# Optimization experiments

Measured on AMD Instinct MI355X. Metric: run time of the kernel, lower is better.

Reference implementation:

```python
import math
import jax, jax.numpy as jnp
from jax import lax
import numpy as np

D_MODEL = 1024
BATCH = 2
SEQ = 16384
DEPTH = 2

CTX_LEN = 256
GRID_W = 64
EPS = 1e-6
HEAD_DIM = 64
ATTN_Q_HEADS = 8
ATTN_KV_HEADS = 2
ATTN_GROUP = ATTN_Q_HEADS // ATTN_KV_HEADS
ATTN_Q_DIM = ATTN_Q_HEADS * HEAD_DIM
ATTN_KV_DIM = ATTN_KV_HEADS * HEAD_DIM
WINDOW = 128
BLOCK = 128
ROPE_BASE = 10000.0
GDN_HEADS = 4
GDN_DK = 128
GDN_DV = 128
GDN_QK_DIM = GDN_HEADS * GDN_DK
GDN_V_DIM = GDN_HEADS * GDN_DV
GDN_CONV = 3
CHUNK = 64
HY_SPLITS = (ATTN_Q_DIM, ATTN_KV_DIM, ATTN_KV_DIM, 2 * GDN_QK_DIM + GDN_V_DIM, GDN_V_DIM, 2 * GDN_HEADS, 2 * GDN_HEADS)
HY_IN = sum(HY_SPLITS)
MIX_WIDTH = ATTN_Q_DIM + GDN_V_DIM
SC_CONV = 3
FFN_HIDDEN = -(-8 * D_MODEL // (3 * 256)) * 256


def rms_norm(x, g):
    xf = x.astype(jnp.float32)
    y = xf * lax.rsqrt(jnp.mean(xf * xf, axis=-1, keepdims=True) + EPS)
    return (y * g.astype(jnp.float32)).astype(x.dtype)


def l2_normalize(x):
    return x * lax.rsqrt(jnp.sum(x * x, axis=-1, keepdims=True) + EPS)


def modulate(h, shift, scale):
    return h * (1 + scale) + shift


def ada_params(cond, w, b):
    return jnp.split(jax.nn.silu(cond) @ w + b, 6, axis=-1)


def centred_depthwise_conv(x, w):
    pad = w.shape[0] // 2
    return lax.conv_general_dilated(x, w[:, None, :].astype(x.dtype), window_strides=(1,), padding=[(pad, pad)],
                                    dimension_numbers=('NWC', 'WIO', 'NWC'), feature_group_count=x.shape[-1])


def axial_rope(length):
    rows = length // GRID_W
    row = jnp.broadcast_to(jnp.arange(rows)[:, None], (rows, GRID_W)).reshape(length).astype(jnp.float32)
    col = jnp.broadcast_to(jnp.arange(GRID_W)[None, :], (rows, GRID_W)).reshape(length).astype(jnp.float32)
    n_freq = HEAD_DIM // 4
    inv_freq = ROPE_BASE ** (-jnp.arange(n_freq, dtype=jnp.float32) / n_freq)
    ang = jnp.concatenate([row[:, None] * inv_freq, col[:, None] * inv_freq], axis=-1)
    return jnp.cos(ang), jnp.sin(ang)


def apply_rope(x, cos, sin):
    half = HEAD_DIM // 2
    xf = x.astype(jnp.float32)
    x1, x2 = xf[..., :half], xf[..., half:]
    cs, sn = cos[None, :, None, :], sin[None, :, None, :]
    return jnp.concatenate([x1 * cs - x2 * sn, x2 * cs + x1 * sn], axis=-1).astype(x.dtype)


def windowed_attention(q, k, v, k_ctx, v_ctx, sink_logit):
    B, L = q.shape[:2]
    n_blocks = L // BLOCK
    span = BLOCK + 2 * WINDOW
    scale = HEAD_DIM ** -0.5
    pad = ((0, 0), (WINDOW, WINDOW), (0, 0), (0, 0))
    kp, vp = jnp.pad(k, pad), jnp.pad(v, pad)
    rel = jnp.arange(span)[None, :] - WINDOW - jnp.arange(BLOCK)[:, None]
    in_band = jnp.abs(rel) <= WINDOW
    s_sink = jnp.broadcast_to(sink_logit[None, :, :, None, None], (B, ATTN_KV_HEADS, ATTN_GROUP, BLOCK, 1))

    def one_block(blk):
        start = blk * BLOCK
        qb = lax.dynamic_slice_in_dim(q, start, BLOCK, axis=1)
        kb = lax.dynamic_slice_in_dim(kp, start, span, axis=1)
        vb = lax.dynamic_slice_in_dim(vp, start, span, axis=1)
        key_pos = start - WINDOW + jnp.arange(span)
        valid = in_band & ((key_pos >= 0) & (key_pos < L))[None, :]
        s_loc = jnp.einsum('bnkgd,bmkd->bkgnm', qb, kb).astype(jnp.float32) * scale
        s_loc = jnp.where(valid, s_loc, -jnp.inf)
        s_ctx = jnp.einsum('bnkgd,bckd->bkgnc', qb, k_ctx).astype(jnp.float32) * scale
        p = jax.nn.softmax(jnp.concatenate([s_loc, s_ctx, s_sink], axis=-1), axis=-1).astype(v.dtype)
        return (jnp.einsum('bkgnm,bmkd->bnkgd', p[..., :span], vb)
                + jnp.einsum('bkgnc,bckd->bnkgd', p[..., span:-1], v_ctx))

    out = lax.map(one_block, jnp.arange(n_blocks))
    return jnp.moveaxis(out, 0, 1).reshape(B, L, ATTN_Q_DIM)


def context_attention(q_ctx, k_ctx, v_ctx, sink_logit):
    B, Lc = q_ctx.shape[:2]
    s = jnp.einsum('bnkgd,bckd->bkgnc', q_ctx, k_ctx).astype(jnp.float32) * HEAD_DIM ** -0.5
    s_sink = jnp.broadcast_to(sink_logit[None, :, :, None, None], s.shape[:-1] + (1,))
    p = jax.nn.softmax(jnp.concatenate([s, s_sink], axis=-1), axis=-1).astype(v_ctx.dtype)
    return jnp.einsum('bkgnc,bckd->bnkgd', p[..., :-1], v_ctx).reshape(B, Lc, ATTN_Q_DIM)


def gated_delta_chunked(q, k, v, g, beta, state0):
    B, H, L, dk = q.shape
    dv = v.shape[-1]
    n = L // CHUNK
    q = q.reshape(B, H, n, CHUNK, dk)
    k = k.reshape(B, H, n, CHUNK, dk)
    v = v.reshape(B, H, n, CHUNK, dv)
    g = jnp.cumsum(g.reshape(B, H, n, CHUNK), axis=-1)
    beta = beta.reshape(B, H, n, CHUNK)
    row = jnp.arange(CHUNK)[:, None]
    col = jnp.arange(CHUNK)[None, :]
    decay = jnp.exp(jnp.where(row >= col, g[..., :, None] - g[..., None, :], -jnp.inf))
    k_beta = k * beta[..., None]
    strict = jnp.where(row > col, jnp.einsum('bhncd,bhnsd->bhncs', k_beta, k) * decay, 0.0)
    eye = jnp.broadcast_to(jnp.eye(CHUNK, dtype=q.dtype), strict.shape)
    t_mat = lax.linalg.triangular_solve(eye + strict, eye, left_side=True, lower=True, unit_diagonal=True)
    u = jnp.einsum('bhncs,bhnse->bhnce', t_mat, v * beta[..., None])
    w = jnp.einsum('bhncs,bhnsd->bhncd', t_mat, k_beta * jnp.exp(g)[..., None])
    qk = jnp.einsum('bhncd,bhnsd->bhncs', q, k) * decay
    q_g = q * jnp.exp(g)[..., None]
    g_last = g[..., -1]
    k_tail = k * jnp.exp(g_last[..., None] - g)[..., None]

    def step(S, xs):
        u_c, w_c, qk_c, qg_c, kt_c, gl_c = xs
        v_new = u_c - jnp.einsum('bhcd,bhde->bhce', w_c, S)
        o_c = jnp.einsum('bhcd,bhde->bhce', qg_c, S) + jnp.einsum('bhcs,bhse->bhce', qk_c, v_new)
        S = S * jnp.exp(gl_c)[..., None, None] + jnp.einsum('bhcd,bhce->bhde', kt_c, v_new)
        return S, o_c

    xs = tuple(jnp.moveaxis(t, 2, 0) for t in (u, w, qk, q_g, k_tail, g_last))
    S, o = lax.scan(step, state0, xs)
    return jnp.moveaxis(o, 0, 2).reshape(B, H, L, dv), S


def gdn_prepare(qkv, a_proj, b_proj, conv_w, a_log, dt_bias):
    B, L, _ = qkv.shape
    qkv = jax.nn.silu(centred_depthwise_conv(qkv, conv_w)).astype(jnp.float32)
    q, k, v = jnp.split(qkv, [GDN_QK_DIM, 2 * GDN_QK_DIM], axis=-1)
    q = l2_normalize(q.reshape(B, L, GDN_HEADS, GDN_DK).transpose(0, 2, 1, 3)) * GDN_DK ** -0.5
    k = l2_normalize(k.reshape(B, L, GDN_HEADS, GDN_DK).transpose(0, 2, 1, 3))
    v = v.reshape(B, L, GDN_HEADS, GDN_DV).transpose(0, 2, 1, 3)
    a = a_proj.astype(jnp.float32).reshape(B, L, 2, GDN_HEADS)
    b = b_proj.astype(jnp.float32).reshape(B, L, 2, GDN_HEADS)
    g = -jnp.exp(a_log.astype(jnp.float32)) * jax.nn.softplus(a + dt_bias.astype(jnp.float32))
    beta = jax.nn.sigmoid(b)
    return q, k, v, g.transpose(2, 0, 3, 1), beta.transpose(2, 0, 3, 1)


def bidirectional_gdn(lat, ctx):
    q, k, v, g, beta = lat
    qc, kc, vc, gc, bc = ctx
    zero = jnp.zeros((q.shape[0], GDN_HEADS, GDN_DK, GDN_DV), jnp.float32)
    rev = lambda t: jnp.flip(t, axis=2)
    oc_f, s_f = gated_delta_chunked(qc, kc, vc, gc[0], bc[0], zero)
    o_f, _ = gated_delta_chunked(q, k, v, g[0], beta[0], s_f)
    oc_b, s_b = gated_delta_chunked(rev(qc), rev(kc), rev(vc), rev(gc[1]), rev(bc[1]), zero)
    o_b, _ = gated_delta_chunked(rev(q), rev(k), rev(v), rev(g[1]), rev(beta[1]), s_b)
    return o_f + rev(o_b), oc_f + rev(oc_b)


def gdn_output(o, z, norm_g):
    B, H, L, dv = o.shape
    o = rms_norm(o.transpose(0, 2, 1, 3), norm_g)
    gate = jax.nn.silu(z.astype(jnp.float32)).reshape(B, L, H, dv)
    return (o * gate).reshape(B, L, H * dv).astype(z.dtype)


def split_hybrid(p):
    idx = np.cumsum(HY_SPLITS)[:-1].tolist()
    return jnp.split(p, idx, axis=-1)


def attn_gdn_mixer(h, hc, w_in, w_out, sink, conv_w, a_log, dt_bias, norm_g, ctx_needed):
    B, L, _ = h.shape
    Lc = hc.shape[1]
    q, k, v, qkv, z, a, b = split_hybrid(h @ w_in)
    qc, kc, vc, qkv_c, z_c, a_c, b_c = split_hybrid(hc @ w_in)
    cos, sin = axial_rope(L)
    q = apply_rope(q.reshape(B, L, ATTN_Q_HEADS, HEAD_DIM), cos, sin).reshape(B, L, ATTN_KV_HEADS, ATTN_GROUP, HEAD_DIM)
    k = apply_rope(k.reshape(B, L, ATTN_KV_HEADS, HEAD_DIM), cos, sin)
    v = v.reshape(B, L, ATTN_KV_HEADS, HEAD_DIM)
    kc = kc.reshape(B, Lc, ATTN_KV_HEADS, HEAD_DIM)
    vc = vc.reshape(B, Lc, ATTN_KV_HEADS, HEAD_DIM)
    sink_logit = sink.reshape(ATTN_KV_HEADS, ATTN_GROUP).astype(jnp.float32)
    attn_out = windowed_attention(q, k, v, kc, vc, sink_logit)
    o, oc = bidirectional_gdn(gdn_prepare(qkv, a, b, conv_w, a_log, dt_bias),
                              gdn_prepare(qkv_c, a_c, b_c, conv_w, a_log, dt_bias))
    y = jnp.concatenate([attn_out, gdn_output(o, z, norm_g)], axis=-1) @ w_out
    if not ctx_needed:
        return y, None
    attn_c = context_attention(qc.reshape(B, Lc, ATTN_KV_HEADS, ATTN_GROUP, HEAD_DIM), kc, vc, sink_logit)
    yc = jnp.concatenate([attn_c, gdn_output(oc, z_c, norm_g)], axis=-1) @ w_out
    return y, yc


def short_conv_mixer(h, w_in, conv_w, w_out):
    b_gate, c_gate, u = jnp.split(h @ w_in, 3, axis=-1)
    return (b_gate * centred_depthwise_conv(c_gate * u, conv_w)) @ w_out


def swiglu(h, w_gate, w_up, w_down):
    return (jax.nn.silu(h @ w_gate) * (h @ w_up)) @ w_down


def setup_inputs(seed: int = 0) -> dict:
    key = jax.random.key(seed)
    ks = jax.random.split(key, 24)
    f32 = jnp.float32
    d = D_MODEL
    n_even = (DEPTH + 1) // 2
    n_odd = DEPTH // 2
    normal = lambda k, shape, s: jax.random.normal(k, shape, f32) * s
    gain = lambda k, shape: 1.0 + 0.02 * jax.random.normal(k, shape, f32)
    dt = jnp.exp(jax.random.uniform(ks[15], (n_even, 2, GDN_HEADS), f32, math.log(1e-3), math.log(1e-1)))
    return {
        'x': normal(ks[0], (BATCH, SEQ, d), 1.0),
        'c': normal(ks[1], (BATCH, d), 1.0),
        'ctx': normal(ks[2], (BATCH, CTX_LEN, d), 1.0),
        'c_ctx': normal(ks[3], (d,), 1.0),
        'ada_w': normal(ks[4], (DEPTH, d, 6 * d), 0.5 * d ** -0.5),
        'ada_b': normal(ks[5], (DEPTH, 6 * d), 0.01),
        'pre_mix_g': gain(ks[6], (DEPTH, d)),
        'post_mix_g': gain(ks[7], (DEPTH, d)),
# ... rest of the reference not shown
```

## Files before the change

### kernel.hip

```cpp
#include <hip/hip_runtime.h>
#include <hip/hip_cooperative_groups.h>
#include <cstdio>
#include <cstdint>
namespace cg = cooperative_groups;

__device__ __forceinline__ int tidx() { int t = (int)threadIdx.x; asm volatile("" : "+v"(t)); return t & 511; }
namespace pg8 {
#define PG8_LAS __attribute__((address_space(3)))
typedef unsigned short bf16_t;
typedef short bf16x8 __attribute__((ext_vector_type(8)));
typedef float f32x4 __attribute__((ext_vector_type(4)));
typedef unsigned u32x4 __attribute__((ext_vector_type(4)));
constexpr int BM = 256, BK = 64, HALF = 128, HTB = HALF * BK * 2  , STAGE_BYTES = 8 * HTB, NXCD = 8, WGM = 8;

__host__ __device__ __forceinline__ int lds_byte(int r, int c) { const int st = (r >> 4) * 2 + (c >> 5), rr = r & 15, cc = c & 31, ob = rr * 64 + cc * 2; return st * 1024 + (ob ^ (((ob >> 9) & 1) << 5)); }
__host__ __device__ __forceinline__ void stage_rc(int b, int& R, int& C) { const int st = b / 1024, sb = b % 1024, swz = sb ^ (((sb >> 9) & 1) << 5); R = (st >> 1) * 16 + swz / 64; C = (st & 1) * 32 + (swz % 64) / 2; }
__host__ __device__ __forceinline__ int perm32(int rho) { const int n = rho >> 4, i = rho & 15; return 8 * (i >> 2) + 4 * n + (i & 3); }

struct Unit { int pm, pn; };
struct Gemm { const bf16_t* A; const bf16_t* Bt; int M, N, K; };

struct StaticOrder {
    int nM, nN, nwg, G, c;
    __host__ __device__ void init(int M, int N, int G_, int c_) { nM = M / BM; nN = N / BM; nwg = nM * nN; G = G_; c = c_; }
// ... 93 lines not shown
            PG8_BAR; PG8_WAIT_L(0); PG8_MMA(0, 1, At, B1); PG8_BAR;
            PG8_LDA(At, 1, 1); PG8_STAGE(PG8_SA(1, 0), a3, voffA);
            PG8_BAR; PG8_WAIT_L(0); PG8_MMA(1, 0, At, B0); PG8_BAR; PG8_SCHED;
            PG8_STAGE(PG8_SB(1, 1), b3 + hstep, voffB);
            PG8_WAIT_V(6); PG8_BAR; PG8_MMA(1, 1, At, B1); PG8_BAR;
            }
        }
        if constexpr (ALIGN_EPI) { if (wr == 0) PG8_BAR; }
        if constexpr (!Epi::AFTER_DRAIN) { E(acc, cur, wr, wc, fr, fq); S.done(cur); }
        if (!has_next) break;
#pragma unroll
        for (int a = 0; a < 2; ++a)
#pragma unroll
            for (int b = 0; b < 2; ++b)
#pragma unroll
                for (int m = 0; m < 4; ++m)
#pragma unroll
                    for (int n = 0; n < 2; ++n) acc[a][b][m][n] = (f32x4){0.f, 0.f, 0.f, 0.f};
        cur = nxt; cA = nA; cB = nB; ++ui;
        if constexpr (ALIGN_EPI) { if (wr == 1) PG8_BAR; }
    }
    PG8_WAIT_V(0);
    if constexpr (!ALIGN_EPI) { if (wr == 0) PG8_BAR; }
    PG8_BAR;
    if constexpr (Epi::AFTER_DRAIN) { E.fused(acc, cur, wr, wc, fr, fq, lds, wid, lane); S.done(cur); }
#undef PG8_SA
#undef PG8_SB
#undef PG8_STAGE
#undef PG8_LDA
#undef PG8_LDB
#undef PG8_MMA
#undef PG8_WAIT_V
#undef PG8_WAIT_L
#undef PG8_BAR
#undef PG8_SCHED
}
}

using pg8::bf16_t; using pg8::bf16x8; using pg8::f32x4; using pg8::u32x4;
typedef unsigned u32x2 __attribute__((ext_vector_type(2)));
#define DI __device__ __forceinline__
#define LAS __attribute__((address_space(3)))
constexpr int DM = 1024, SEQL = 16384, NB = 2, NLAT = NB * SEQL, CTXL = 256, NCTX = NB * CTXL, MROWS = NLAT + NCTX;
constexpr int FF = 2816, NPROJ = 2816, PG_LD = 1536, ATT_LD = 768, HYIN = 2832;
constexpr size_t OUT_ATT = (size_t)40 << 20;
constexpr int NCHUNK = MROWS / 64;
constexpr int NREC = NCHUNK * 4 * 2;
constexpr int REC_BYTES = 73728, REC_W = 0, REC_QG = 16384, REC_KTT = 32768, REC_QK = 49152, REC_UT = 57344;
constexpr int REC_IN_WS = 3640;
constexpr float EPS = 1e-6f;
constexpr int LDS_BYTES = 163840;
constexpr size_t MiB = 1u << 20;
constexpr size_t OFF_MOD = 1 * MiB, OFF_ROPE = OFF_MOD + 512 * 1024, OFF_EGL = OFF_ROPE + 256 * 1024, OFF_AB = 2 * MiB, OFF_SSQ = 5 * MiB, OFF_WT = 8 * MiB;
constexpr size_t OFF_H = 58 * MiB, OFF_Z = 124 * MiB, OFF_QN = 157 * MiB, OFF_KN = 190 * MiB, OFF_VN = 223 * MiB, OFF_BIG = 256 * MiB, OFF_Y = 124 * MiB, OFF_O = 190 * MiB, OFF_X16 = 190 * MiB;
constexpr size_t WS_NEED = 512 * MiB;
constexpr size_t OFF_PROG = OFF_EGL + 32 * 1024;
constexpr size_t WT_IN = 0, WT_OUT = WT_IN + (size_t)2816 * 1024, WT_GU0 = WT_OUT + (size_t)1024 * 1024, WT_DN0 = WT_GU0 + (size_t)5632 * 1024, WT_SCIN = WT_DN0 + (size_t)1024 * 2816,
                 WT_SCOUT = WT_SCIN + (size_t)3072 * 1024, WT_GU1 = WT_SCOUT + (size_t)1024 * 1024, WT_DN1 = WT_GU1 + (size_t)5632 * 1024, WT_END = WT_DN1 + (size_t)1024 * 2816;

struct Args {
    const float* x; const float* c; const float* ctx; const float* c_ctx; const float* ada_w; const float* ada_b; const float* pre_mix_g; const float* post_mix_g; const float* pre_ffn_g; const float* post_ffn_g;
    const float* hy_w_in; const float* hy_w_out; const float* attn_sink; const float* gdn_conv_w; const float* gdn_a_log; const float* gdn_dt_bias; const float* gdn_norm_g;
    const float* sc_w_in; const float* sc_conv_w; const float* sc_w_out; const float* ffn_w_gate; const float* ffn_w_up; const float* ffn_w_down;
    float* out; unsigned char* ws; int ph_lo, ph_hi;
};

DI unsigned f2bf(float f) { unsigned u = __float_as_uint(f); return (u + 0x7fffu + ((u >> 16) & 1u)) >> 16; }
typedef float f32x2_t __attribute__((ext_vector_type(2)));
typedef __bf16 bf16x2_t __attribute__((ext_vector_type(2)));
DI unsigned pk2(float lo, float hi) { f32x2_t v = {lo, hi}; bf16x2_t b = __builtin_convertvector(v, bf16x2_t); return __builtin_bit_cast(unsigned, b); }
DI float bflo(unsigned u) { return __uint_as_float(u << 16); }
DI float bfhi(unsigned u) { return __uint_as_float(u & 0xffff0000u); }
DI float bf1(bf16_t h) { return __uint_as_float(((unsigned)h) << 16); }
DI float wave_sum(float v) {
#pragma unroll
    for (int o = 32; o; o >>= 1) v += __shfl_xor(v, o);
    return v;
}
DI float siluf(float x) { return x * __builtin_amdgcn_rcpf(1.f + __expf(-x)); }
DI f32x4 mfma16(bf16x8 a, bf16x8 b, f32x4 c) { return __builtin_amdgcn_mfma_f32_16x16x32_bf16(a, b, c, 0, 0, 0); }
DI bf16x8 pack2(f32x4 a, f32x4 b) { u32x4 p; p.x = pk2(a[0], a[1]); p.y = pk2(a[2], a[3]); p.z = pk2(b[0], b[1]); p.w = pk2(b[2], b[3]); return __builtin_bit_cast(bf16x8, p); }
DI bf16x8 ldf16(const char* p) { return *(const bf16x8*)p; }
DI bf16x8 ldf8x2(const char* p) { u32x2 lo = *(const u32x2*)p; u32x2 hi = *(const u32x2*)(p + 32); u32x4 v; v.x = lo.x; v.y = lo.y; v.z = hi.x; v.w = hi.y; return __builtin_bit_cast(bf16x8, v); }
DI void unpack8(u32x4 v, float (&f)[8]) { f[0] = bflo(v.x); f[1] = bfhi(v.x); f[2] = bflo(v.y); f[3] = bfhi(v.y); f[4] = bflo(v.z); f[5] = bfhi(v.z); f[6] = bflo(v.w); f[7] = bfhi(v.w); }
DI u32x4 pack8(const float (&f)[8]) { u32x4 v; v.x = pk2(f[0], f[1]); v.y = pk2(f[2], f[3]); v.z = pk2(f[4], f[5]); v.w = pk2(f[6], f[7]); return v; }

DI unsigned char* rec_ptr(const Args& a, int r) { return r < REC_IN_WS ? a.ws + OFF_BIG + (size_t)r * REC_BYTES : (unsigned char*)a.out + (size_t)(r - REC_IN_WS) * REC_BYTES; }

struct EpiProj {
    static constexpr bool PERM = true, AFTER_DRAIN = false;
    bf16_t* AT; bf16_t* P; bf16_t* Z;
    DI void operator()(const f32x4 (&acc)[2][2][4][2], const pg8::Unit& u, int wr, int wc, int fr, int fq) const {
        const int row0 = u.pm * 256 + wr * 64 + fr; bf16_t* base; int ld, colt;
        if (u.pn < 3) { base = AT; ld = ATT_LD; colt = u.pn * 256; } else if (u.pn < 9) { base = P; ld = PG_LD; colt = (u.pn - 3) * 256; } else { base = Z; ld = 512; colt = (u.pn - 9) * 256; }
        const int col0 = colt + wc * 32 + 8 * fq;
#pragma unroll
        for (int ai = 0; ai < 2; ++ai)
#pragma unroll
            for (int m = 0; m < 4; ++m) { bf16_t* rowp = base + (size_t)(row0 + ai * 128 + m * 16) * ld + col0;
#pragma unroll
                for (int bj = 0; bj < 2; ++bj) { const f32x4 v0 = acc[ai][bj][m][0], v1 = acc[ai][bj][m][1]; u32x4 w;
                    w.x = pg8::cvt_pk_bf16(v0[0], v0[1]); w.y = pg8::cvt_pk_bf16(v0[2], v0[3]); w.z = pg8::cvt_pk_bf16(v1[0], v1[1]); w.w = pg8::cvt_pk_bf16(v1[2], v1[3]);
                    *(u32x4*)(rowp + bj * 128) = w; } }
    }
};
struct EpiAct {
    static constexpr bool PERM = true, AFTER_DRAIN = false;
// ... 317 lines not shown
              for (int kt = 0; kt < 4; ++kt) { const bf16x8 k0 = ldf16(kp + kt * 16 * 144), k1 = ldf16(kp + kt * 16 * 144 + 64);
#pragma unroll
                  for (int j = 0; j < 2; ++j) { f32x4 z = {0.f, 0.f, 0.f, 0.f}; z = mfma16(k0, Qf[j][0], z); sc[j][kt] = mfma16(k1, Qf[j][1], z); } } }
            const int kbase = q0 - 128 + kk * 64;
            const bool need_mask = pass == 0 && (kk == 0 || kk == 4 || kbase < 0 || kbase + 64 > SEQL);
            if (need_mask) {
#pragma unroll
                for (int j = 0; j < 2; ++j) { const int qi = qi0 + j * 16;
#pragma unroll
                    for (int kt = 0; kt < 4; ++kt)
#pragma unroll
                        for (int r = 0; r < 4; ++r) { const int k = kbase + kt * 16 + fq * 4 + r; const bool v = k >= 0 && k < SEQL && (qi - k) <= 128 && (k - qi) <= 128; sc[j][kt][r] = v ? sc[j][kt][r] : -1e30f; } }
            }
            bf16x8 Pb[2][2];
#pragma unroll
            for (int j = 0; j < 2; ++j) {
                float mx = m_run[j];
#pragma unroll
                for (int kt = 0; kt < 4; ++kt) mx = fmaxf(fmaxf(mx, fmaxf(sc[j][kt][0], sc[j][kt][1])), fmaxf(sc[j][kt][2], sc[j][kt][3]));
                mx = fmaxf(mx, __shfl_xor(mx, 16)); mx = fmaxf(mx, __shfl_xor(mx, 32));
                const float alpha = __builtin_amdgcn_exp2f(m_run[j] - mx); m_run[j] = mx;
                float ps = 0.f;
#pragma unroll
                for (int kt = 0; kt < 4; ++kt)
#pragma unroll
                    for (int r = 0; r < 4; ++r) { const float pv = __builtin_amdgcn_exp2f(sc[j][kt][r] - mx); sc[j][kt][r] = pv; ps += pv; }
                l_run[j] = l_run[j] * alpha + ps;
                Pb[j][0] = pack2(sc[j][0], sc[j][1]); Pb[j][1] = pack2(sc[j][2], sc[j][3]);
#pragma unroll
                for (int dt = 0; dt < 4; ++dt) O[j][dt] = O[j][dt] * alpha;
            }
            { const char* vp = smem + AT_VT + fr * AT_VT_STRIDE + (kk * 64 + fq * 8) * 2;
#pragma unroll
              for (int dt = 0; dt < 4; ++dt)
#pragma unroll
                  for (int kp = 0; kp < 2; ++kp) { const bf16x8 vf = ldf16(vp + dt * 16 * AT_VT_STRIDE + kp * 64);
                      O[0][dt] = mfma16(vf, Pb[0][kp], O[0][dt]); O[1][dt] = mfma16(vf, Pb[1][kp], O[1][dt]); } }
        }
        __syncthreads();
    }
#pragma unroll
    for (int j = 0; j < 2; ++j) {
        float l = l_run[j]; l += __shfl_xor(l, 16); l += __shfl_xor(l, 32);
        const float inv = 1.f / l;
        bf16_t* op = MIX + ((size_t)b * SEQL + qi0 + j * 16) * DM + hq * 64 + fq * 4;
#pragma unroll
        for (int dt = 0; dt < 4; ++dt) { u32x2 w; w.x = pk2(O[j][dt][0] * inv, O[j][dt][1] * inv); w.y = pk2(O[j][dt][2] * inv, O[j][dt][3] * inv); *(u32x2*)(op + dt * 16) = w; }
    }
}
DI void phase3a(const Args& a, char* smem) { conv_rows(a); }

constexpr int PR_Q = 0, PR_K = 17408, PR_KT = 34816, PR_KB = 53248, PR_VT = 71680, PR_AS = 90112, PR_TS = 107520, PR_TB = 124928, PR_GC = 134144, PR_BETA = 134400;
DI float softplusf(float x) { return fmaxf(x, 0.f) + log1pf(expf(-fabsf(x))); }
struct PrepIn { u32x4 lq[2], lk[2], lv[2]; float av, bv; };
DI void prep_load(const Args& a, int r, PrepIn& in) {
    const int dir = r & 1, h = (r >> 1) & 3, cidx = r >> 3, base = cidx * 64;
    const int tid = tidx(), lane = tid & 63;
    const bf16_t* QN = (const bf16_t*)(a.ws + OFF_QN); const bf16_t* KN = (const bf16_t*)(a.ws + OFF_KN); const bf16_t* VN = (const bf16_t*)(a.ws + OFF_VN);
    const float* AB = (const float*)(a.ws + OFF_AB);
#pragma unroll
    for (int it = 0; it < 2; ++it) { const int idx = tid + it * 512, rr = idx & 63, q = idx >> 6; const int tok = dir ? base + 63 - rr : base + rr;
        const size_t go = (size_t)tok * 512 + h * 128 + q * 8; in.lq[it] = *(const u32x4*)(QN + go); in.lk[it] = *(const u32x4*)(KN + go); in.lv[it] = *(const u32x4*)(VN + go); }
    { const int tok = dir ? base + 63 - lane : base + lane; in.av = AB[(size_t)tok * 16 + dir * 4 + h]; in.bv = AB[(size_t)tok * 16 + 8 + dir * 4 + h]; }
}
#define LDS_BARRIER() do { asm volatile("s_waitcnt lgkmcnt(0)" ::: "memory"); __builtin_amdgcn_s_barrier(); asm volatile("" ::: "memory"); } while (0)
DI void prep_unit(const Args& a, char* smem, int r, const PrepIn& in) {
    const int dir = r & 1, h = (r >> 1) & 3, cidx = r >> 3;
    const int tid = tidx(), lane = tid & 63, wid = tid >> 6, fr = lane & 15, fq = lane >> 4;
    float* gc = (float*)(smem + PR_GC); float* beta = (float*)(smem + PR_BETA);
    int slot_;
    { int bb, st; if (cidx < 512) { bb = cidx >> 8; const int n = cidx & 255; st = 4 + (dir ? 255 - n : n); } else { bb = (cidx - 512) >> 2; const int n = (cidx - 512) & 3; st = dir ? 3 - n : n; }
      slot_ = ((bb * 4 + h) * 2 + dir) * 260 + st; }
    const int slot = slot_;
    unsigned char* rec = rec_ptr(a, slot);
    u32x4 lq[2], lk[2], lv[2];
#pragma unroll
    for (int it = 0; it < 2; ++it) { lq[it] = in.lq[it]; lk[it] = in.lk[it]; lv[it] = in.lv[it]; }
    if (wid == 0) {
        const float av = in.av, bv = in.bv;
        float gv = -expf(a.gdn_a_log[dir * 4 + h]) * softplusf(av + a.gdn_dt_bias[dir * 4 + h]);
#pragma unroll
        for (int o = 1; o < 64; o <<= 1) { const float t = __shfl_up(gv, o); if (lane >= o) gv += t; }
        gc[lane] = gv; beta[lane] = 1.f / (1.f + expf(-bv));
        if (lane == 63) ((float*)(a.ws + OFF_EGL))[slot] = expf(gv);
    }
    LDS_BARRIER();
#pragma unroll
    for (int it = 0; it < 2; ++it) {
        const int idx = tid + it * 512, rr = idx & 63, q = idx >> 6;
        const u32x4 qv = lq[it], kv = lk[it], vv = lv[it];
        *(u32x4*)(smem + PR_Q + rr * 272 + q * 16) = qv; *(u32x4*)(smem + PR_K + rr * 272 + q * 16) = kv;
        float kf[8], vf[8]; unpack8(kv, kf); unpack8(vv, vf);
        const float bt = beta[rr], be = bt * __expf(gc[rr]);
        bf16_t* kt = (bf16_t*)(smem + PR_KT) + (q * 8) * 72 + rr; bf16_t* kb = (bf16_t*)(smem + PR_KB) + (q * 8) * 72 + rr; bf16_t* vt = (bf16_t*)(smem + PR_VT) + (q * 8) * 72 + rr;
#pragma unroll
        for (int e = 0; e < 8; ++e) { kt[e * 72] = (bf16_t)f2bf(kf[e]); kb[e * 72] = (bf16_t)f2bf(kf[e] * be); vt[e * 72] = (bf16_t)f2bf(vf[e] * bt); }
    }
    LDS_BARRIER();
    float* As = (float*)(smem + PR_AS); float* Ts = (float*)(smem + PR_TS);
#pragma unroll
    for (int tt = 0; tt < 2; ++tt) {
        const int t = wid * 2 + tt, mt = t >> 2, nt = t & 3;
        f32x4 kk = {0.f, 0.f, 0.f, 0.f}, qk = {0.f, 0.f, 0.f, 0.f};
#pragma unroll
        for (int ks = 0; ks < 4; ++ks) {
            const bf16x8 am = ldf16(smem + PR_K + (mt * 16 + fr) * 272 + ks * 64 + fq * 16);
            const bf16x8 bk = ldf16(smem + PR_K + (nt * 16 + fr) * 272 + ks * 64 + fq * 16);
            const bf16x8 bq = ldf16(smem + PR_Q + (nt * 16 + fr) * 272 + ks * 64 + fq * 16);
            kk = mfma16(am, bk, kk); qk = mfma16(am, bq, qk);
        }
        const int i = nt * 16 + fr; const float gi = gc[i], bi = beta[i];
        f32x4 av; u32x2 qw; float qv[4];
#pragma unroll
        for (int j4 = 0; j4 < 4; ++j4) { const int j = mt * 16 + fq * 4 + j4; const float dg = gi - gc[j];
            const float edg = __expf(dg); av[j4] = (i > j) ? bi * kk[j4] * edg : 0.f; qv[j4] = (i >= j) ? qk[j4] * edg : 0.f; }
        *(f32x4*)(As + i * 68 + mt * 16 + fq * 4) = av;
        qw.x = pk2(qv[0], qv[1]); qw.y = pk2(qv[2], qv[3]);
        *(u32x2*)(rec + REC_QK + (i * 64 + (mt >> 1) * 32 + fq * 8 + (mt & 1) * 4) * 2) = qw;
    }
    LDS_BARRIER();
    if (wid == 0) {
        const int bI = lane >> 4, c = lane & 15; float x[16];
#pragma unroll
        for (int i = 0; i < 16; ++i) { float sacc = (i == c) ? 1.f : 0.f; const float* ar = As + (bI * 16 + i) * 68 + bI * 16;
#pragma unroll
            for (int j = 0; j < i; ++j) sacc -= ar[j] * x[j];
            x[i] = sacc; }
#pragma unroll
        for (int i = 0; i < 16; ++i) Ts[(bI * 16 + i) * 68 + bI * 16 + c] = x[i];
    }
    LDS_BARRIER();
    { float* scr = (float*)(smem + PR_TB) + wid * 16 * 17;
#pragma unroll
      for (int bI = 1; bI < 4; ++bI) {
          if (wid < bI) { const int bJ = wid; f32x4 racc = {0.f, 0.f, 0.f, 0.f};
              for (int bK = bJ; bK < bI; ++bK) {
#pragma unroll
                  for (int kk = 0; kk < 4; ++kk) { const float av = As[(bI * 16 + fr) * 68 + bK * 16 + kk * 4 + fq], bv = Ts[(bK * 16 + kk * 4 + fq) * 68 + bJ * 16 + fr];
                      racc = __builtin_amdgcn_mfma_f32_16x16x4f32(av, bv, racc, 0, 0, 0); } }
#pragma unroll
              for (int j = 0; j < 4; ++j) scr[(fq * 4 + j) * 17 + fr] = racc[j];
              asm volatile("s_waitcnt lgkmcnt(0)" ::: "memory"); __builtin_amdgcn_wave_barrier();
              f32x4 tacc = {0.f, 0.f, 0.f, 0.f};
#pragma unroll
              for (int kk = 0; kk < 4; ++kk) { const float av = Ts[(bI * 16 + fr) * 68 + bI * 16 + kk * 4 + fq], bv = scr[(kk * 4 + fq) * 17 + fr];
                  tacc = __builtin_amdgcn_mfma_f32_16x16x4f32(av, bv, tacc, 0, 0, 0); }
#pragma unroll
              for (int j = 0; j < 4; ++j) Ts[(bI * 16 + fq * 4 + j) * 68 + bJ * 16 + fr] = -tacc[j];
          }
          LDS_BARRIER();
      } }
    for (int idx = tid; idx < 2048; idx += 512) { const int i = idx >> 5, j2 = (idx & 31) * 2; const bool up = (j2 >> 4) > (i >> 4);
        *(unsigned*)(smem + PR_TB + i * 144 + j2 * 2) = up ? 0u : pk2(Ts[i * 68 + j2], Ts[i * 68 + j2 + 1]); }
    LDS_BARRIER();
#pragma unroll
    for (int tt = 0; tt < 4; ++tt) {
        const int t = wid * 4 + tt;
        { const int ct = t & 3, et = t >> 2; f32x4 acc = {0.f, 0.f, 0.f, 0.f};
#pragma unroll
          for (int ks = 0; ks < 2; ++ks) acc = mfma16(ldf16(smem + PR_TB + (ct * 16 + fr) * 144 + ks * 64 + fq * 16), ldf16(smem + PR_VT + (et * 16 + fr) * 144 + ks * 64 + fq * 16), acc);
          u32x2 w; w.x = pk2(acc[0], acc[1]); w.y = pk2(acc[2], acc[3]);
          *(u32x2*)(rec + REC_UT + ((et * 16 + fr) * 64 + ct * 16 + fq * 4) * 2) = w; }
        { const int ct = t & 3, dt = t >> 2; f32x4 acc = {0.f, 0.f, 0.f, 0.f};
#pragma unroll
          for (int ks = 0; ks < 2; ++ks) acc = mfma16(ldf16(smem + PR_KB + (dt * 16 + fr) * 144 + ks * 64 + fq * 16), ldf16(smem + PR_TB + (ct * 16 + fr) * 144 + ks * 64 + fq * 16), acc);
          u32x2 w; w.x = pk2(acc[0], acc[1]); w.y = pk2(acc[2], acc[3]);
          *(u32x2*)(rec + REC_W + ((ct * 16 + fr) * 128 + (dt >> 1) * 32 + fq * 8 + (dt & 1) * 4) * 2) = w; }
    }
    const float glast = gc[63];
    for (int idx = tid; idx < 1024; idx += 512) {
        { const int rr = idx >> 4, q = idx & 15; float f[8]; unpack8(*(const u32x4*)(smem + PR_Q + rr * 272 + q * 16), f); const float e = __expf(gc[rr]);
#pragma unroll
          for (int j = 0; j < 8; ++j) f[j] *= e;
          const int p0 = (q >> 2) * 32 + ((q >> 1) & 1) * 4; u32x2 w0, w1; w0.x = pk2(f[0], f[1]); w0.y = pk2(f[2], f[3]); w1.x = pk2(f[4], f[5]); w1.y = pk2(f[6], f[7]);
          *(u32x2*)(rec + REC_QG + (rr * 128 + p0 + ((2 * q) & 3) * 8) * 2) = w0; *(u32x2*)(rec + REC_QG + (rr * 128 + p0 + ((2 * q + 1) & 3) * 8) * 2) = w1; }
        { const int d = idx >> 3, q = idx & 7; float f[8]; unpack8(*(const u32x4*)(smem + PR_KT + d * 144 + q * 16), f);
#pragma unroll
          for (int j = 0; j < 8; ++j) f[j] *= __expf(glast - gc[q * 8 + j]);
          const int p0 = (q >> 2) * 32 + ((q >> 1) & 1) * 4; u32x2 w0, w1; w0.x = pk2(f[0], f[1]); w0.y = pk2(f[2], f[3]); w1.x = pk2(f[4], f[5]); w1.y = pk2(f[6], f[7]);
          *(u32x2*)(rec + REC_KTT + (d * 64 + p0 + ((2 * q) & 3) * 8) * 2) = w0; *(u32x2*)(rec + REC_KTT + (d * 64 + p0 + ((2 * q + 1) & 3) * 8) * 2) = w1; }
    }
    LDS_BARRIER();
}
DI void phase3b(const Args& a, char* smem) {
    const int G = (int)gridDim.x; int r = (int)blockIdx.x;
    PrepIn cur, nxt;
    if (r < NREC) prep_load(a, r, cur);
    for (; r < NREC; r += G) {
        if (r + G < NREC) prep_load(a, r + G, nxt);
        prep_unit(a, smem, r, cur);
        cur = nxt;
    }
}

constexpr int SC_W = 0, SC_QG = 18432, SC_KTT = 36864, SC_QK = 57344, SC_UT = 67584, SC_EGL = 70144, SC_BUF = 70160, SC_NP = 3712, SC_OST = 2 * 70160;
DI int scan_rec(int b, int h, int dir, int step) { return ((b * 4 + h) * 2 + dir) * 260 + step; }
#define SC_BARRIER() do { asm volatile("s_waitcnt lgkmcnt(0)" ::: "memory"); __builtin_amdgcn_s_barrier(); asm volatile("" ::: "memory"); } while (0)
DI void scan_unit(const Args& a, char* smem, int u) {
    const int sl = u & 7, chain = u >> 3, dir = chain & 1, h = (chain >> 1) & 3, b = chain >> 3, e0 = sl * 16;
    const int tid = tidx(), lane = tid & 63, wid = __builtin_amdgcn_readfirstlane(tid >> 6), fr = lane & 15, fq = lane >> 4;
    const float* EGL = (const float*)(a.ws + OFF_EGL);
    bf16_t* Ob = (bf16_t*)(a.ws + OFF_O) + (size_t)dir * NLAT * 512;
    constexpr int NSTEP = 260;
    if (wid == 0) {
        f32x4 S[8];
#pragma unroll
        for (int i = 0; i < 8; ++i) S[i] = (f32x4){0.f, 0.f, 0.f, 0.f};
        for (int step = -1; step <= NSTEP; ++step) {
            if (step >= 0 && step < NSTEP) {
                const char* buf = smem + (step & 1) * SC_BUF;
                const float egl = *(const float*)(buf + SC_EGL);
                if (sl == 0 && lane == 0) __hip_atomic_store((unsigned*)(a.ws + OFF_PROG) + chain * 16, (unsigned)step, __ATOMIC_RELAXED, __HIP_MEMORY_SCOPE_AGENT);
                const char* pw = buf + SC_W + fr * 288 + fq * 16; const char* pq = buf + SC_QG + fr * 288 + fq * 16;
                const char* pk = buf + SC_QK + fr * 160 + fq * 16; const char* pt = buf + SC_KTT + fr * 160 + fq * 16;
                bf16x8 fa[8], fb[8];
#define LD_WQ(F, ct) do { _Pragma("unroll") for (int kk = 0; kk < 4; ++kk) { F[kk] = ldf16(pw + (ct) * 16 * 288 + kk * 64); F[4 + kk] = ldf16(pq + (ct) * 16 * 288 + kk * 64); } } while (0)
#define LD_QK(F) do { _Pragma("unroll") for (int ct = 0; ct < 4; ++ct) { F[2 * ct] = ldf16(pk + ct * 16 * 160); F[2 * ct + 1] = ldf16(pk + ct * 16 * 160 + 64); } } while (0)
#define LD_KT(F, d0) do { _Pragma("unroll") for (int dd = 0; dd < 4; ++dd) { F[2 * dd] = ldf16(pt + ((d0) + dd) * 16 * 160); F[2 * dd + 1] = ldf16(pt + ((d0) + dd) * 16 * 160 + 64); } } while (0)
#define MM_WQ(F, ct) do { f32x4 acc = {0.f, 0.f, 0.f, 0.f}, accq = {0.f, 0.f, 0.f, 0.f}; \
        _Pragma("unroll") for (int kk = 0; kk < 4; ++kk) { acc = mfma16(F[kk], Sb[kk], acc); accq = mfma16(F[4 + kk], Sb[kk], accq); } \
        vn[ct][0] = bflo(uu[ct].x) - acc[0]; vn[ct][1] = bfhi(uu[ct].x) - acc[1]; vn[ct][2] = bflo(uu[ct].y) - acc[2]; vn[ct][3] = bfhi(uu[ct].y) - acc[3]; oo[ct] = accq; } while (0)
                LD_WQ(fa, 0);
                u32x2 uu[4];
#pragma unroll
                for (int ct = 0; ct < 4; ++ct) uu[ct] = *(const u32x2*)(buf + SC_UT + fr * 160 + (ct * 16 + fq * 4) * 2);
                bf16x8 Sb[4];
#pragma unroll
                for (int kk = 0; kk < 4; ++kk) Sb[kk] = pack2(S[2 * kk], S[2 * kk + 1]);
                f32x4 vn[4], oo[4];
                LD_WQ(fb, 1); __builtin_amdgcn_sched_barrier(0);
                MM_WQ(fa, 0); __builtin_amdgcn_sched_barrier(0);
                LD_WQ(fa, 2); __builtin_amdgcn_sched_barrier(0);
                MM_WQ(fb, 1); __builtin_amdgcn_sched_barrier(0);
                LD_WQ(fb, 3); __builtin_amdgcn_sched_barrier(0);
                MM_WQ(fa, 2); __builtin_amdgcn_sched_barrier(0);
                LD_QK(fa); __builtin_amdgcn_sched_barrier(0);
                MM_WQ(fb, 3); __builtin_amdgcn_sched_barrier(0);
                LD_KT(fb, 0); __builtin_amdgcn_sched_barrier(0);
// ... 157 lines not shown
#pragma unroll
        for (int e = 0; e < 8; ++e) { const int ch = part * 512 + lane * 8 + e; w0[part][e] = a.sc_conv_w[ch]; w1[part][e] = a.sc_conv_w[1024 + ch]; w2[part][e] = a.sc_conv_w[2048 + ch]; }
    const u32x4 zero4 = {0u, 0u, 0u, 0u};
    for (int blk = blockIdx.x * 8 + wid; blk < NLAT / 16; blk += gridDim.x * 8) {
        const int r0 = blk * 16, t0 = r0 & (SEQL - 1);
        u32x4 xp[2], xc[2], xn[2], xnn[2], bg[2], bgn[2], bgnn[2];
#pragma unroll
        for (int part = 0; part < 2; ++part) { const bf16_t* p = CU + (size_t)r0 * DM + part * 512 + lane * 8; const bf16_t* pb = BG + (size_t)r0 * DM + part * 512 + lane * 8;
            xc[part] = *(const u32x4*)p; xp[part] = t0 > 0 ? *(const u32x4*)(p - DM) : zero4; xn[part] = t0 + 1 < SEQL ? *(const u32x4*)(p + DM) : zero4;
            bg[part] = *(const u32x4*)pb; bgn[part] = *(const u32x4*)(pb + DM); }
        for (int i = 0; i < 16; ++i) {
            const int row = r0 + i, t = t0 + i;
#pragma unroll
            for (int part = 0; part < 2; ++part) { xnn[part] = (i < 15 && t + 2 < SEQL) ? *(const u32x4*)(CU + (size_t)(row + 2) * DM + part * 512 + lane * 8) : zero4;
                bgnn[part] = i < 14 ? *(const u32x4*)(BG + (size_t)(row + 2) * DM + part * 512 + lane * 8) : zero4; }
#pragma unroll
            for (int part = 0; part < 2; ++part) {
                float fc[8], fp[8], fn[8], fb[8], o[8]; unpack8(xc[part], fc); unpack8(xp[part], fp); unpack8(xn[part], fn); unpack8(bg[part], fb);
#pragma unroll
                for (int e = 0; e < 8; ++e) o[e] = fb[e] * (w0[part][e] * fp[e] + w1[part][e] * fc[e] + w2[part][e] * fn[e]);
                *(u32x4*)(MIX + (size_t)row * DM + part * 512 + lane * 8) = pack8(o);
            }
#pragma unroll
            for (int part = 0; part < 2; ++part) { xp[part] = xc[part]; xc[part] = xn[part]; xn[part] = xnn[part]; bg[part] = bgn[part]; bgn[part] = bgnn[part]; }
        }
    }
}

#ifndef ONLY_PH
#define ONLY_PH -1
#endif
#define PHASE_ON(n) ((ONLY_PH) < 0 || (ONLY_PH) == (n))
constexpr int N_PHASES = 18;
__global__ void __launch_bounds__(512, 2) fwd_megakernel(Args a) {
    extern __shared__ __attribute__((aligned(16))) char smem[];
    cg::grid_group grid = cg::this_grid();
    const float* MOD = (const float*)(a.ws + OFF_MOD);
    const bf16_t* WT = (const bf16_t*)(a.ws + OFF_WT);
    bf16_t* H = (bf16_t*)(a.ws + OFF_H);
    bf16_t* BIG = (bf16_t*)(a.ws + OFF_BIG);
    bf16_t* Y = (bf16_t*)(a.ws + OFF_Y); float* SSQ = (float*)(a.ws + OFF_SSQ);
    const int lo = a.ph_lo, hi = a.ph_hi;
#define IN(k) (PHASE_ON(k) && lo <= (k) && (k) < hi)
#define SEAM(k) do { if (lo <= (k) && (k) + 1 < hi) grid.sync(); } while (0)
#ifndef DBL
#define DBL 0u
#endif
#ifndef XSYNC
#define XSYNC 0
#endif
#define PH(k, ...) do { if (IN(k)) { __VA_ARGS__; if (((DBL) >> (k)) & 1u) { grid.sync(); __VA_ARGS__; } } SEAM(k); } while (0)
    PH(0, phase0(a, smem););
    PH(1, phase1(a, smem););
    PH(2, { EpiProj E; E.AT = (bf16_t*)((unsigned char*)a.out + OUT_ATT); E.P = BIG; E.Z = (bf16_t*)(a.ws + OFF_Z); run_gemm(smem, H, WT + WT_IN, MROWS, NPROJ, 1024, E); });
    PH(3, phase3a(a, smem););
    PH(4, phase3b(a, smem););
    PH(5, phase4(a, smem););
    PH(6, phase5(a););
    PH(7, { EpiY E; E.Y = Y; E.SSQ = SSQ; run_gemm(smem, H, WT + WT_OUT, NLAT, 1024, 1024, E); });
    PH(8, rowpass<true, false>(a, a.x, a.ws + OFF_X16, MOD + 2 * 1024, 6144, a.post_mix_g, a.pre_ffn_g, MOD + 3 * 1024, MOD + 4 * 1024, 6144, true););
    PH(9, { EpiAct E; E.O = BIG; run_gemm(smem, H, WT + WT_GU0, NLAT, 5632, 1024, E); });
    PH(10, { EpiY E; E.Y = Y; E.SSQ = SSQ; run_gemm(smem, BIG, WT + WT_DN0, NLAT, 1024, FF, E); });
    PH(11, rowpass<false, false>(a, a.ws + OFF_X16, a.ws + OFF_X16, MOD + 5 * 1024, 6144, a.post_ffn_g, a.pre_mix_g + 1024, MOD + 3 * 6144 + 0 * 1024, MOD + 3 * 6144 + 1 * 1024, 6144, true););
    PH(12, { EpiSc E; E.CU = BIG; E.BG = BIG + (size_t)NLAT * DM; run_gemm(smem, H, WT + WT_SCIN, NLAT, 3072, 1024, E); });
    PH(13, phase12(a););
    PH(14, { EpiY E; E.Y = Y; E.SSQ = SSQ; run_gemm(smem, H, WT + WT_SCOUT, NLAT, 1024, 1024, E); });
    PH(15, rowpass<false, false>(a, a.ws + OFF_X16, a.ws + OFF_X16, MOD + 3 * 6144 + 2 * 1024, 6144, a.post_mix_g + 1024, a.pre_ffn_g + 1024, MOD + 3 * 6144 + 3 * 1024, MOD + 3 * 6144 + 4 * 1024, 6144, true););
    PH(16, { EpiAct E; E.O = BIG; run_gemm(smem, H, WT + WT_GU1, NLAT, 5632, 1024, E); });
    PH(17, { EpiY E; E.Y = Y; E.SSQ = SSQ; run_gemm(smem, BIG, WT + WT_DN1, NLAT, 1024, FF, E); });
    PH(18, rowpass<false, true>(a, a.ws + OFF_X16, a.out, MOD + 3 * 6144 + 5 * 1024, 6144, a.post_ffn_g + 1024, nullptr, nullptr, nullptr, 0, false););
}

extern "C" void kernel_launch(void* const* d_in, const int* in_sizes, int n_in, void* d_out, int out_size, void* d_ws, size_t ws_size, hipStream_t stream) {
    static int grid = 0;
    if (grid == 0) {
        if (n_in != 23 || ws_size < WS_NEED) { fprintf(stderr, "kernel_launch: unexpected n_in %d / ws %zu\n", n_in, ws_size); grid = -1; return; }
        int dev = 0, cus = 0, per_cu = 0;
        hipGetDevice(&dev); hipDeviceGetAttribute(&cus, hipDeviceAttributeMultiprocessorCount, dev);
        hipFuncSetAttribute((const void*)fwd_megakernel, hipFuncAttributeMaxDynamicSharedMemorySize, LDS_BYTES);
        hipOccupancyMaxActiveBlocksPerMultiprocessor(&per_cu, (const void*)fwd_megakernel, 512, LDS_BYTES);
        if (per_cu < 1) { fprintf(stderr, "kernel_launch: occupancy query says %d blocks/CU\n", per_cu); per_cu = 1; }
        grid = cus * 1;
        (void)hipGetLastError();
    }
    if (grid < 0) return;
    Args a{};
    const float** f = (const float**)&a;
    for (int i = 0; i < 23; ++i) f[i] = (const float*)d_in[i];
    a.out = (float*)d_out; a.ws = (unsigned char*)d_ws; a.ph_lo = 0; a.ph_hi = N_PHASES + 1;
    void* args[] = {&a};
    hipError_t e = hipLaunchCooperativeKernel((const void*)fwd_megakernel, dim3(grid), dim3(512), args, LDS_BYTES, stream);
    if (e != hipSuccess) fprintf(stderr, "cooperative launch failed: %s (grid %d)\n", hipGetErrorString(e), grid);
}
```

Measured before the change: 2.781 ms.

## Fuse GDN short conv, SiLU and L2 norm into chunk prep stage

Removes the separate conv_rows phase (phase 3a) that read the projected q/k/v, applied the depthwise conv, SiLU and L2 normalisation, and wrote normalised QN/KN/VN to the workspace. The prep stage now loads raw projected rows directly, gets neighbouring tokens through lane shuffles plus explicit halo loads at chunk edges, applies the conv from weights staged in LDS, and reduces the per-row sum of squares through LDS. This saves one grid phase, one grid sync and a full write and re-read of the q/k/v intermediates. In exchange prep does more arithmetic, extra edge loads and an extra LDS reduction, and it uses more registers, which could lower occupancy. The GEMM epilogue now writes the projection output to a new workspace offset.

```diff
diff --git a/kernel.hip b/kernel.hip
--- a/kernel.hip
+++ b/kernel.hip
@@ -169,7 +169,7 @@
 constexpr int LDS_BYTES = 163840;
 constexpr size_t MiB = 1u << 20;
 constexpr size_t OFF_MOD = 1 * MiB, OFF_ROPE = OFF_MOD + 512 * 1024, OFF_EGL = OFF_ROPE + 256 * 1024, OFF_AB = 2 * MiB, OFF_SSQ = 5 * MiB, OFF_WT = 8 * MiB;
-constexpr size_t OFF_H = 58 * MiB, OFF_Z = 124 * MiB, OFF_QN = 157 * MiB, OFF_KN = 190 * MiB, OFF_VN = 223 * MiB, OFF_BIG = 256 * MiB, OFF_Y = 124 * MiB, OFF_O = 190 * MiB, OFF_X16 = 190 * MiB;
+constexpr size_t OFF_H = 58 * MiB, OFF_Z = 124 * MiB, OFF_QN = 157 * MiB, OFF_KN = 190 * MiB, OFF_VN = 223 * MiB, OFF_BIG = 256 * MiB, OFF_Y = 124 * MiB, OFF_O = 190 * MiB, OFF_X16 = 190 * MiB, OFF_PG = 157 * MiB;
 constexpr size_t WS_NEED = 512 * MiB;
 constexpr size_t OFF_PROG = OFF_EGL + 32 * 1024;
 constexpr size_t WT_IN = 0, WT_OUT = WT_IN + (size_t)2816 * 1024, WT_GU0 = WT_OUT + (size_t)1024 * 1024, WT_DN0 = WT_GU0 + (size_t)5632 * 1024, WT_SCIN = WT_DN0 + (size_t)1024 * 2816,
@@ -593,17 +593,29 @@
 
 constexpr int PR_Q = 0, PR_K = 17408, PR_KT = 34816, PR_KB = 53248, PR_VT = 71680, PR_AS = 90112, PR_TS = 107520, PR_TB = 124928, PR_GC = 134144, PR_BETA = 134400;
 DI float softplusf(float x) { return fmaxf(x, 0.f) + log1pf(expf(-fabsf(x))); }
-struct PrepIn { u32x4 lq[2], lk[2], lv[2]; float av, bv; };
+struct PrepIn { u32x4 x[2][3], ed[2][3]; float av, bv; };
+constexpr int PR_CW = 134656;
 DI void prep_load(const Args& a, int r, PrepIn& in) {
     const int dir = r & 1, h = (r >> 1) & 3, cidx = r >> 3, base = cidx * 64;
     const int tid = tidx(), lane = tid & 63;
-    const bf16_t* QN = (const bf16_t*)(a.ws + OFF_QN); const bf16_t* KN = (const bf16_t*)(a.ws + OFF_KN); const bf16_t* VN = (const bf16_t*)(a.ws + OFF_VN);
+    const bf16_t* PG = (const bf16_t*)(a.ws + OFF_PG);
     const float* AB = (const float*)(a.ws + OFF_AB);
-#pragma unroll
-    for (int it = 0; it < 2; ++it) { const int idx = tid + it * 512, rr = idx & 63, q = idx >> 6; const int tok = dir ? base + 63 - rr : base + rr;
-        const size_t go = (size_t)tok * 512 + h * 128 + q * 8; in.lq[it] = *(const u32x4*)(QN + go); in.lk[it] = *(const u32x4*)(KN + go); in.lv[it] = *(const u32x4*)(VN + go); }
+    int t0, len; if (base < NLAT) { t0 = base & (SEQL - 1); len = SEQL; } else { t0 = (base - NLAT) & (CTXL - 1); len = CTXL; }
+    const u32x4 zero4 = {0u, 0u, 0u, 0u};
+    const bool lo_side = (lane == 0) != (dir != 0);
+    const bool edge = lane == 0 || lane == 63;
+    const bool ev = edge && (lo_side ? t0 > 0 : t0 + 64 < len);
+    const int etok = lo_side ? base - 1 : base + 64;
+#pragma unroll
+    for (int it = 0; it < 2; ++it) { const int q = (tid >> 6) + it * 8; const int tok = dir ? base + 63 - lane : base + lane;
+#pragma unroll
+        for (int part = 0; part < 3; ++part) { const int col = part * 512 + h * 128 + q * 8;
+            in.x[it][part] = *(const u32x4*)(PG + (size_t)tok * PG_LD + col);
+            in.ed[it][part] = ev ? *(const u32x4*)(PG + (size_t)etok * PG_LD + col) : zero4; } }
     { const int tok = dir ? base + 63 - lane : base + lane; in.av = AB[(size_t)tok * 16 + dir * 4 + h]; in.bv = AB[(size_t)tok * 16 + 8 + dir * 4 + h]; }
 }
+DI u32x4 shfl4_up(u32x4 v) { u32x4 r; r.x = __shfl_up(v.x, 1); r.y = __shfl_up(v.y, 1); r.z = __shfl_up(v.z, 1); r.w = __shfl_up(v.w, 1); return r; }
+DI u32x4 shfl4_dn(u32x4 v) { u32x4 r; r.x = __shfl_down(v.x, 1); r.y = __shfl_down(v.y, 1); r.z = __shfl_down(v.z, 1); r.w = __shfl_down(v.w, 1); return r; }
 #define LDS_BARRIER() do { asm volatile("s_waitcnt lgkmcnt(0)" ::: "memory"); __builtin_amdgcn_s_barrier(); asm volatile("" ::: "memory"); } while (0)
 DI void prep_unit(const Args& a, char* smem, int r, const PrepIn& in) {
     const int dir = r & 1, h = (r >> 1) & 3, cidx = r >> 3;
@@ -614,9 +626,19 @@
       slot_ = ((bb * 4 + h) * 2 + dir) * 260 + st; }
     const int slot = slot_;
     unsigned char* rec = rec_ptr(a, slot);
-    u32x4 lq[2], lk[2], lv[2];
-#pragma unroll
-    for (int it = 0; it < 2; ++it) { lq[it] = in.lq[it]; lk[it] = in.lk[it]; lv[it] = in.lv[it]; }
+    const float* CW = (const float*)(smem + PR_CW); float* SSP = (float*)(smem + PR_AS);
+    float yv[2][3][8];
+#pragma unroll
+    for (int it = 0; it < 2; ++it) { const int idx = tid + it * 512, rr = idx & 63, q = idx >> 6;
+#pragma unroll
+        for (int part = 0; part < 3; ++part) { float fc[8], fp[8], fn[8];
+            const u32x4 xc = in.x[it][part], up = shfl4_up(xc), dn = shfl4_dn(xc), ed = in.ed[it][part];
+            const u32x4 fromlo = lane == 0 ? ed : up, fromhi = lane == 63 ? ed : dn;
+            unpack8(xc, fc); unpack8(dir ? fromhi : fromlo, fp); unpack8(dir ? fromlo : fromhi, fn);
+            const float* cw = CW + part * 512 + h * 128 + q * 8; float ss = 0.f;
+#pragma unroll
+            for (int e = 0; e < 8; ++e) { const float cv = cw[e] * fp[e] + cw[1536 + e] * fc[e] + cw[3072 + e] * fn[e]; const float y = siluf(cv); yv[it][part][e] = y; ss += y * y; }
+            if (part < 2) SSP[(part * 64 + rr) * 16 + q] = ss; } }
     if (wid == 0) {
         const float av = in.av, bv = in.bv;
         float gv = -expf(a.gdn_a_log[dir * 4 + h]) * softplusf(av + a.gdn_dt_bias[dir * 4 + h]);
@@ -629,7 +651,13 @@
 #pragma unroll
     for (int it = 0; it < 2; ++it) {
         const int idx = tid + it * 512, rr = idx & 63, q = idx >> 6;
-        const u32x4 qv = lq[it], kv = lk[it], vv = lv[it];
+        float sq = 0.f, sk = 0.f;
+#pragma unroll
+        for (int j = 0; j < 16; ++j) { sq += SSP[rr * 16 + j]; sk += SSP[(64 + rr) * 16 + j]; }
+        const float rq = rsqrtf(sq + EPS) * 0.08838834764831845f, rk = rsqrtf(sk + EPS);
+#pragma unroll
+        for (int e = 0; e < 8; ++e) { yv[it][0][e] *= rq; yv[it][1][e] *= rk; }
+        const u32x4 qv = pack8(yv[it][0]), kv = pack8(yv[it][1]), vv = pack8(yv[it][2]);
         *(u32x4*)(smem + PR_Q + rr * 272 + q * 16) = qv; *(u32x4*)(smem + PR_K + rr * 272 + q * 16) = kv;
         float kf[8], vf[8]; unpack8(kv, kf); unpack8(vv, vf);
         const float bt = beta[rr], be = bt * __expf(gc[rr]);
@@ -725,6 +753,8 @@
 }
 DI void phase3b(const Args& a, char* smem) {
     const int G = (int)gridDim.x; int r = (int)blockIdx.x;
+    { float* CWs = (float*)(smem + PR_CW); for (int i = tidx(); i < 4608; i += 512) CWs[i] = a.gdn_conv_w[i]; }
+    __syncthreads();
     PrepIn cur, nxt;
     if (r < NREC) prep_load(a, r, cur);
     for (; r < NREC; r += G) {
@@ -988,8 +1018,7 @@
 #define PH(k, ...) do { if (IN(k)) { __VA_ARGS__; if (((DBL) >> (k)) & 1u) { grid.sync(); __VA_ARGS__; } } SEAM(k); } while (0)
     PH(0, phase0(a, smem););
     PH(1, phase1(a, smem););
-    PH(2, { EpiProj E; E.AT = (bf16_t*)((unsigned char*)a.out + OUT_ATT); E.P = BIG; E.Z = (bf16_t*)(a.ws + OFF_Z); run_gemm(smem, H, WT + WT_IN, MROWS, NPROJ, 1024, E); });
-    PH(3, phase3a(a, smem););
+    PH(2, { EpiProj E; E.AT = (bf16_t*)((unsigned char*)a.out + OUT_ATT); E.P = (bf16_t*)(a.ws + OFF_PG); E.Z = (bf16_t*)(a.ws + OFF_Z); run_gemm(smem, H, WT + WT_IN, MROWS, NPROJ, 1024, E); });
     PH(4, phase3b(a, smem););
     PH(5, phase4(a, smem););
     PH(6, phase5(a););
```

New measurement: 2.775 ms. About the same (-0.2%).
